# Kernel tuning notes

Measured on AMD Instinct MI355X. Metric: run time of the kernel, lower is better.

## Reference

```python
"""One layer of a conditioned hybrid streaming-encoder trunk (post-norm, DeepNorm scaling).

Inputs:  x (BATCH, SEQ, D_MODEL) float32 residual stream, c (BATCH, D_MODEL) float32 per-sequence
         conditioning vector, plus per-layer parameters stacked on a leading DEPTH axis.
Output:  (BATCH, SEQ, D_MODEL) float32.

Per layer:
  token-mixing sub-layer: h = adaLN(x; c); one combined input projection partitioned into
    [S5 input | diff-attn q | diff-attn k | diff-attn v | gate_ssm | gate_attn];
    branch A = S5 complex-diagonal SSM (associative scan) + GELU/GLU, branch B = chunk-causal
    differential attention (NoPE); each branch projected to D_MODEL, merged by per-channel
    sigmoid gates, one output projection; x <- LN(alpha*x + gate_c * out).
  channel sub-layer: h = adaLN(x; c); convolutional GLU (causal depthwise conv width 3 on the gate
    half before SiLU); x <- LN(alpha*x + gate_c * out).
"""
import math
import jax, jax.numpy as jnp
from jax import lax

D_MODEL = 1024
BATCH = 16
SEQ = 4096
DEPTH = 1

CHUNK = 64
Q_BLOCK = 128
ATT_HEADS = 8
ATT_HEAD_DIM = 64
ATT_V_DIM = 2 * ATT_HEAD_DIM
ATT_QK_WIDTH = 2 * ATT_HEADS * ATT_HEAD_DIM
ATT_V_WIDTH = ATT_HEADS * ATT_V_DIM
SSM_GROUP = 16
SSM_WIDTH = D_MODEL
SSM_GROUPS = SSM_WIDTH // SSM_GROUP
SSM_STATE = 64
DT_MIN = 1e-3
DT_MAX = 1e-1
D_FF = 2816
CONV_W = 3
IN_WIDTH = SSM_WIDTH + 2 * ATT_QK_WIDTH + ATT_V_WIDTH + 2 * D_MODEL
DEEPNORM_ALPHA = (2.0 * DEPTH) ** 0.25
DEEPNORM_BETA = (8.0 * DEPTH) ** -0.25
LN_EPS = 1e-5
RMS_EPS = 1e-5


def _layernorm(x):
    xf = x.astype(jnp.float32)
    mu = jnp.mean(xf, axis=-1, keepdims=True)
    var = jnp.mean(jnp.square(xf - mu), axis=-1, keepdims=True)
    return ((xf - mu) * lax.rsqrt(var + LN_EPS)).astype(x.dtype)


def _cmul(ar, ai, br, bi):
    return ar * br - ai * bi, ar * bi + ai * br


def _s5_branch(u, lam_re, lam_im, log_dt, b_re, b_im, c_re, c_im, d_skip, w_glu, b_glu):
    bsz, seq, _ = u.shape
    ug = u.reshape(bsz, seq, SSM_GROUPS, SSM_GROUP)
    dt = jnp.exp(log_dt)[:, None]
    mag = jnp.exp(lam_re * dt)
    ab_re = mag * jnp.cos(lam_im * dt)
    ab_im = mag * jnp.sin(lam_im * dt)
    den = lam_re * lam_re + lam_im * lam_im
    nr = ab_re - 1.0
    ni = ab_im
    coef_re = (nr * lam_re + ni * lam_im) / den
    coef_im = (ni * lam_re - nr * lam_im) / den
    bb_re, bb_im = _cmul(coef_re[..., None], coef_im[..., None], b_re, b_im)
    bu_re = jnp.einsum('bsgc,gpc->bsgp', ug, bb_re)
    bu_im = jnp.einsum('bsgc,gpc->bsgp', ug, bb_im)
    a_re = jnp.broadcast_to(ab_re, (1, seq) + ab_re.shape)
    a_im = jnp.broadcast_to(ab_im, (1, seq) + ab_im.shape)

    def combine(left, right):
        a1r, a1i, b1r, b1i = left
        a2r, a2i, b2r, b2i = right
        ar, ai = _cmul(a2r, a2i, a1r, a1i)
        br, bi = _cmul(a2r, a2i, b1r, b1i)
        return ar, ai, br + b2r, bi + b2i

    _, _, s_re, s_im = lax.associative_scan(combine, (a_re, a_im, bu_re, bu_im), axis=1)
    y = jnp.einsum('bsgp,gcp->bsgc', s_re, c_re) - jnp.einsum('bsgp,gcp->bsgc', s_im, c_im)
    y = y.reshape(bsz, seq, SSM_WIDTH) + d_skip * u
    z = jax.nn.gelu(y)
    return z * jax.nn.sigmoid(z @ w_glu + b_glu)


def _diff_attention(q, k, v, lam, subln_g, lambda_init):
    bsz, seq = q.shape[0], q.shape[1]
    nb = seq // Q_BLOCK
    k1 = k[:, :, :, 0, :]
    k2 = k[:, :, :, 1, :]
    qb = q.reshape(bsz, nb, Q_BLOCK, ATT_HEADS, 2, ATT_HEAD_DIM).transpose(1, 0, 2, 3, 4, 5)
    key_chunk = jnp.arange(seq) // CHUNK
    scale = ATT_HEAD_DIM ** -0.5

    def block(args):
        qi, i = args
        q_chunk = (i * Q_BLOCK + jnp.arange(Q_BLOCK)) // CHUNK
        mask = key_chunk[None, :] <= q_chunk[:, None]
        s1 = jnp.einsum('bqhd,bkhd->bhqk', qi[:, :, :, 0, :], k1).astype(jnp.float32) * scale
        s2 = jnp.einsum('bqhd,bkhd->bhqk', qi[:, :, :, 1, :], k2).astype(jnp.float32) * scale
        p1 = jax.nn.softmax(jnp.where(mask, s1, -jnp.inf), axis=-1)
        p2 = jax.nn.softmax(jnp.where(mask, s2, -jnp.inf), axis=-1)
        w = (p1 - lam * p2).astype(v.dtype)
        return jnp.einsum('bhqk,bkhe->bqhe', w, v)

    o = lax.map(block, (qb, jnp.arange(nb)))
    o = o.transpose(1, 0, 2, 3, 4).reshape(bsz, seq, ATT_HEADS, ATT_V_DIM)
    of = o.astype(jnp.float32)
    of = of * lax.rsqrt(jnp.mean(of * of, axis=-1, keepdims=True) + RMS_EPS)
    o = (of.astype(o.dtype) * subln_g) * (1.0 - lambda_init)
    return o.reshape(bsz, seq, ATT_V_WIDTH)


def setup_inputs(seed: int = 0) -> dict:
    key = jax.random.key(seed)
    ks = jax.random.split(key, 40)
    f32 = jnp.float32
    L, D, G, P = DEPTH, D_MODEL, SSM_GROUPS, SSM_STATE

    def nrm(k, shape, std):
        return std * jax.random.normal(k, shape, f32)

    n = jnp.arange(P, dtype=f32)
    return {
        "x": nrm(ks[0], (BATCH, SEQ, D), 1.0),
        "c": nrm(ks[1], (BATCH, D), 1.0),
        "w_mod": nrm(ks[2], (L, D, 6 * D), 0.5 * D ** -0.5),
        "b_mod": nrm(ks[3], (L, 6 * D), 0.02),
        "w_in": nrm(ks[4], (L, D, IN_WIDTH), D ** -0.5),
        "ssm_lambda_re": -0.5 + nrm(ks[5], (L, G, P), 0.01),
        "ssm_lambda_im": math.pi * n + nrm(ks[6], (L, G, P), 0.01),
        "ssm_log_dt": jax.random.uniform(ks[7], (L, G), f32, math.log(DT_MIN), math.log(DT_MAX)),
        "ssm_b_re": nrm(ks[8], (L, G, P, SSM_GROUP), (2.0 * SSM_GROUP) ** -0.5),
        "ssm_b_im": nrm(ks[9], (L, G, P, SSM_GROUP), (2.0 * SSM_GROUP) ** -0.5),
        "ssm_c_re": nrm(ks[10], (L, G, SSM_GROUP, P), (2.0 * P) ** -0.5),
        "ssm_c_im": nrm(ks[11], (L, G, SSM_GROUP, P), (2.0 * P) ** -0.5),
        "ssm_d": nrm(ks[12], (L, SSM_WIDTH), 1.0),
        "ssm_w_glu": nrm(ks[13], (L, SSM_WIDTH, SSM_WIDTH), SSM_WIDTH ** -0.5),
        "ssm_b_glu": nrm(ks[14], (L, SSM_WIDTH), 0.02),
        "att_lambda_q1": nrm(ks[15], (L, ATT_HEAD_DIM), 0.1),
        "att_lambda_k1": nrm(ks[16], (L, ATT_HEAD_DIM), 0.1),
        "att_lambda_q2": nrm(ks[17], (L, ATT_HEAD_DIM), 0.1),
        "att_lambda_k2": nrm(ks[18], (L, ATT_HEAD_DIM), 0.1),
        "att_subln_g": 1.0 + nrm(ks[19], (L, ATT_V_DIM), 0.02),
        "w_branch_ssm": nrm(ks[20], (L, SSM_WIDTH, D), SSM_WIDTH ** -0.5),
        "w_branch_att": nrm(ks[21], (L, ATT_V_WIDTH, D), ATT_V_WIDTH ** -0.5),
        "w_out": nrm(ks[22], (L, D, D), DEEPNORM_BETA * D ** -0.5),
        "ln1_g": 1.0 + nrm(ks[23], (L, D), 0.02),
        "ln1_b": nrm(ks[24], (L, D), 0.02),
        "w_up": nrm(ks[25], (L, D, 2 * D_FF), D ** -0.5),
        "conv_w": nrm(ks[26], (L, CONV_W, 1, D_FF), CONV_W ** -0.5),
        "conv_b": nrm(ks[27], (L, D_FF), 0.02),
        "w_down": nrm(ks[28], (L, D_FF, D), DEEPNORM_BETA * D_FF ** -0.5),
        "ln2_g": 1.0 + nrm(ks[29], (L, D), 0.02),
        "ln2_b": nrm(ks[30], (L, D), 0.02),
    }


def reference(x, c, w_mod, b_mod, w_in, ssm_lambda_re, ssm_lambda_im, ssm_log_dt, ssm_b_re, ssm_b_im,
              ssm_c_re, ssm_c_im, ssm_d, ssm_w_glu, ssm_b_glu, att_lambda_q1, att_lambda_k1,
              att_lambda_q2, att_lambda_k2, att_subln_g, w_branch_ssm, w_branch_att, w_out,
              ln1_g, ln1_b, w_up, conv_w, conv_b, w_down, ln2_g, ln2_b):
    bsz, seq, _ = x.shape
    cond = jax.nn.silu(c)
    splits = [SSM_WIDTH, SSM_WIDTH + ATT_QK_WIDTH, SSM_WIDTH + 2 * ATT_QK_WIDTH,
              SSM_WIDTH + 2 * ATT_QK_WIDTH + ATT_V_WIDTH,
              SSM_WIDTH + 2 * ATT_QK_WIDTH + ATT_V_WIDTH + D_MODEL]
    for l in range(DEPTH):
        lambda_init = 0.8 - 0.6 * math.exp(-0.3 * l)
        mod = (cond @ w_mod[l] + b_mod[l])[:, None, :]
        sh1, sc1, g1, sh2, sc2, g2 = jnp.split(mod, 6, axis=-1)

        h = _layernorm(x) * (1.0 + sc1) + sh1
        proj = h @ w_in[l]
        u, q, k, v, gs, ga = jnp.split(proj, splits, axis=-1)
        y_ssm = _s5_branch(u, ssm_lambda_re[l], ssm_lambda_im[l], ssm_log_dt[l], ssm_b_re[l],
                           ssm_b_im[l], ssm_c_re[l], ssm_c_im[l], ssm_d[l], ssm_w_glu[l], ssm_b_glu[l])
        lq1 = att_lambda_q1[l].astype(jnp.float32)
        lk1 = att_lambda_k1[l].astype(jnp.float32)
        lq2 = att_lambda_q2[l].astype(jnp.float32)
        lk2 = att_lambda_k2[l].astype(jnp.float32)
        lam = jnp.exp(jnp.sum(lq1 * lk1)) - jnp.exp(jnp.sum(lq2 * lk2)) + lambda_init
        y_att = _diff_attention(q.reshape(bsz, seq, ATT_HEADS, 2, ATT_HEAD_DIM),
                                k.reshape(bsz, seq, ATT_HEADS, 2, ATT_HEAD_DIM),
                                v.reshape(bsz, seq, ATT_HEADS, ATT_V_DIM),
                                lam, att_subln_g[l], lambda_init)
        merged = (jax.nn.sigmoid(gs) * (y_ssm @ w_branch_ssm[l])
                  + jax.nn.sigmoid(ga) * (y_att @ w_branch_att[l]))
        out = merged @ w_out[l]
        x = _layernorm(DEEPNORM_ALPHA * x + g1 * out) * ln1_g[l] + ln1_b[l]

        h2 = _layernorm(x) * (1.0 + sc2) + sh2
        a, val = jnp.split(h2 @ w_up[l], 2, axis=-1)
        a = lax.conv_general_dilated(a, conv_w[l], window_strides=(1,), padding=[(CONV_W - 1, 0)],
                                     dimension_numbers=('NWC', 'WIO', 'NWC'),
                                     feature_group_count=D_FF) + conv_b[l]
        f = (jax.nn.silu(a) * val) @ w_down[l]
        x = _layernorm(DEEPNORM_ALPHA * x + g2 * f) * ln2_g[l] + ln2_b[l]
    return x
```

## Files before the change

kernel.hip:

```cpp
#include <hip/hip_runtime.h>
#include <hip/hip_cooperative_groups.h>
#include <cstdio>
#include <cstdint>
namespace cg = cooperative_groups;
namespace pg8 {
#define PG8_LAS __attribute__((address_space(3)))
typedef unsigned short bf16_t;
typedef short bf16x8 __attribute__((ext_vector_type(8)));
typedef float f32x4 __attribute__((ext_vector_type(4)));
typedef unsigned u32x4 __attribute__((ext_vector_type(4)));
constexpr int BM = 256, BK = 64, HALF = 128, HTB = HALF * BK * 2  , STAGE_BYTES = 8 * HTB, NXCD = 8, WGM = 8;

__host__ __device__ __forceinline__ int lds_byte(int r, int c) { const int st = (r >> 4) * 2 + (c >> 5), rr = r & 15, cc = c & 31, ob = rr * 64 + cc * 2; return st * 1024 + (ob ^ (((ob >> 9) & 1) << 5)); }
__host__ __device__ __forceinline__ void stage_rc(int b, int& R, int& C) { const int st = b / 1024, sb = b % 1024, swz = sb ^ (((sb >> 9) & 1) << 5); R = (st >> 1) * 16 + swz / 64; C = (st & 1) * 32 + (swz % 64) / 2; }
__host__ __device__ __forceinline__ int perm32(int rho) { const int n = rho >> 4, i = rho & 15; return 8 * (i >> 2) + 4 * n + (i & 3); }

struct Unit { int pm, pn; };
struct Gemm { const bf16_t* A; const bf16_t* Bt; int lda, ldb, K; };

struct StaticOrder {
    int nM, nN, nwg, G, c;
    __host__ __device__ void init(int M, int N, int G_, int c_) { nM = M / BM; nN = N / BM; nwg = nM * nN; G = G_; c = c_; }
    __host__ __device__ bool next(int i, Unit& u) const {
        const long L = (long)i * G + c; if (L >= nwg) return false;
        int wgid = (int)L; { const int q = nwg / NXCD, r = nwg % NXCD, xcd = wgid % NXCD, off = wgid / NXCD; wgid = (xcd < r ? xcd * (q + 1) : r * (q + 1) + (xcd - r) * q) + off; }
        const int nig = WGM * nN, gid = wgid / nig, fm = gid * WGM, gsz = (nM - fm) < WGM ? (nM - fm) : WGM;
        u.pm = fm + ((wgid % nig) % gsz); u.pn = (wgid % nig) / gsz; return true;
    }
    __device__ __forceinline__ void a_ready(const Unit&) const {}
    __device__ __forceinline__ void done(const Unit&) const {}
};

__device__ __forceinline__ unsigned cvt_pk_bf16(float lo, float hi) { unsigned r; asm volatile("v_cvt_pk_bf16_f32 %0, %1, %2" : "=v"(r) : "v"(lo), "v"(hi)); return r; }

__device__ __forceinline__ float bf_lo(unsigned u) { return __uint_as_float(u << 16); }
__device__ __forceinline__ float bf_hi(unsigned u) { return __uint_as_float(u & 0xffff0000u); }
__device__ __forceinline__ float sigmoidf_fast(float x) { return __builtin_amdgcn_rcpf(1.0f + __expf(-x)); }
__device__ __forceinline__ void unpack8(const u32x4 w, float (&f)[8]) { f[0] = bf_lo(w.x); f[1] = bf_hi(w.x); f[2] = bf_lo(w.y); f[3] = bf_hi(w.y); f[4] = bf_lo(w.z); f[5] = bf_hi(w.z); f[6] = bf_lo(w.w); f[7] = bf_hi(w.w); }
enum { EP_PROJ = 0, EP_GLU = 1, EP_BS = 2, EP_BA = 3, EP_OUT = 4, EP_UP = 5, EP_DOWN = 6 };
template <int MODE> struct Epi {
    static constexpr bool PERM = (MODE != EP_OUT && MODE != EP_DOWN), AFTER_DRAIN = false;
    bf16_t* O; int ldo;
    const bf16_t* X1; int ldx1;
    const bf16_t* X2; int ldx2;
    const float* bias;
    float* F; const float* R; const float* gate; float alpha;
    float qscale;
    __device__ __forceinline__ void operator()(const f32x4 (&acc)[2][2][4][2], const Unit& u, int wr, int wc, int fr, int fq) const {
        if constexpr (PERM) {
            const int row0 = u.pm * BM + wr * 64 + fr, col0 = u.pn * BM + wc * 32 + 8 * fq;
            float sc = 1.f; if (MODE == EP_PROJ) { const int colt = u.pn * BM; if (colt >= 1024 && colt < 2048) sc = qscale; }
            float bv[2][8];
            if (MODE == EP_GLU) {
#pragma unroll
                for (int bj = 0; bj < 2; ++bj) { const f32x4 b0 = *(const f32x4*)(bias + col0 + bj * HALF), b1 = *(const f32x4*)(bias + col0 + bj * HALF + 4);
                    bv[bj][0] = b0[0]; bv[bj][1] = b0[1]; bv[bj][2] = b0[2]; bv[bj][3] = b0[3]; bv[bj][4] = b1[0]; bv[bj][5] = b1[1]; bv[bj][6] = b1[2]; bv[bj][7] = b1[3]; }
            }
#pragma unroll
            for (int ai = 0; ai < 2; ++ai)
#pragma unroll
                for (int m = 0; m < 4; ++m) {
                    const size_t row = (size_t)(row0 + ai * HALF + m * 16);
#pragma unroll
                    for (int bj = 0; bj < 2; ++bj) {
                        const int col = col0 + bj * HALF;
                        float v[8];
#pragma unroll
                        for (int j = 0; j < 4; ++j) { v[j] = acc[ai][bj][m][0][j]; v[4 + j] = acc[ai][bj][m][1][j]; }
                        if (MODE == EP_PROJ) {
#pragma unroll
                            for (int j = 0; j < 8; ++j) v[j] *= sc;
                        }
                        if (MODE == EP_GLU) {
                            float z[8]; unpack8(*(const u32x4*)(X1 + row * ldx1 + col), z);
#pragma unroll
                            for (int j = 0; j < 8; ++j) v[j] = z[j] * sigmoidf_fast(v[j] + bv[bj][j]);
                        }
                        if (MODE == EP_BS) {
                            float gt[8]; unpack8(*(const u32x4*)(X1 + row * ldx1 + col), gt);
#pragma unroll
                            for (int j = 0; j < 8; ++j) v[j] = sigmoidf_fast(gt[j]) * v[j];
                        }
                        if (MODE == EP_BA) {
                            float gt[8], m1[8]; unpack8(*(const u32x4*)(X1 + row * ldx1 + col), gt); unpack8(*(const u32x4*)(X2 + row * ldx2 + col), m1);
#pragma unroll
                            for (int j = 0; j < 8; ++j) v[j] = m1[j] + sigmoidf_fast(gt[j]) * v[j];
                        }
                        u32x4 w; w.x = cvt_pk_bf16(v[0], v[1]); w.y = cvt_pk_bf16(v[2], v[3]); w.z = cvt_pk_bf16(v[4], v[5]); w.w = cvt_pk_bf16(v[6], v[7]);
                        *(u32x4*)(O + row * ldo + col) = w;
                    }
                    asm volatile("" ::: "memory");
                }
        } else {
            const int row0 = u.pm * BM + wr * 64 + fr, col0 = u.pn * BM + wc * 32 + 4 * fq;
            const float* gp = gate + (size_t)((u.pm * BM) >> 12) * 6144;
            f32x4 gv[2][2];
#pragma unroll
            for (int bj = 0; bj < 2; ++bj)
#pragma unroll
                for (int n = 0; n < 2; ++n) gv[bj][n] = *(const f32x4*)(gp + col0 + bj * HALF + n * 16);
#pragma unroll
            for (int ai = 0; ai < 2; ++ai)
#pragma unroll
                for (int m = 0; m < 4; ++m) {
                    const size_t off = (size_t)(row0 + ai * HALF + m * 16) * 1024 + col0;
#pragma unroll
                    for (int bj = 0; bj < 2; ++bj)
#pragma unroll
                        for (int n = 0; n < 2; ++n) { const f32x4 rs = *(const f32x4*)(R + off + bj * HALF + n * 16);
                            *(f32x4*)(F + off + bj * HALF + n * 16) = rs * alpha + gv[bj][n] * acc[ai][bj][m][n]; }
                    asm volatile("" ::: "memory");
                }
        }
    }
};

template <class Epi, class Sched, bool ALIGN_EPI = false, bool SP2 = false>
__device__ __forceinline__ void gemm_phase(PG8_LAS unsigned char* lds, const Gemm g, const Sched& S, const Epi& E) {
    int tid_ = threadIdx.x; asm volatile("" : "+v"(tid_)); const int tid = tid_, wid = __builtin_amdgcn_readfirstlane(tid >> 6), lane = tid & 63, wr = wid >> 2, wc = wid & 3, fr = lane & 15, fq = lane >> 4;
    const int K = g.K, nt = K / BK;
    unsigned voffA[2], voffB[2];
#pragma unroll
    for (int i = 0; i < 2; ++i) { int R, C; stage_rc(tid * 16 + i * 8192, R, C); const int Rb = Epi::PERM ? ((R & ~31) + perm32(R & 31)) : R;
        voffA[i] = (unsigned)(R * g.lda + C) * 2u; voffB[i] = (unsigned)(Rb * g.ldb + C) * 2u; }
    const size_t kstep = (size_t)(BK * 2);
    const size_t hstepA = (size_t)HALF * g.lda * 2, hstepB = (size_t)HALF * g.ldb * 2;
    const size_t tstepA = 2 * hstepA, tstepB = 2 * hstepB;
    const unsigned ldsw = (unsigned)wid * 1024u;
    const int aoff = lds_byte(wr * 64 + fr, fq * 8), boff = lds_byte(wc * 32 + fr, fq * 8);
#define PG8_SA(b, h) (((b) * 2 + (h)) * HTB)
#define PG8_SB(b, h) ((4 + (b) * 2 + (h)) * HTB)
// ... 359 lines not shown
__device__ __forceinline__ float bfl(unsigned u) { return __uint_as_float(u << 16); }
__device__ __forceinline__ float bfh(unsigned u) { return __uint_as_float(u & 0xffff0000u); }
__device__ __forceinline__ float wave_sum(float v) {
#pragma unroll
    for (int o = 1; o < 64; o <<= 1) v += __shfl_xor(v, o);
    return v;
}
__device__ __forceinline__ float sigm(float x) { return 1.0f / (1.0f + __expf(-x)); }

struct Args { const float* in[31]; float* out; unsigned char* ws; };
typedef const Args __attribute__((address_space(4)))* KArgs;
__device__ __forceinline__ KArgs kargs() { unsigned long long p = (unsigned long long)__builtin_amdgcn_kernarg_segment_ptr(); asm volatile("" : "+s"(p)); return (KArgs)p; }

typedef GAS unsigned gu32;
#define XB_TMO      128
#define XB_XCNT(j)  (256  + 64 * (j))
#define XB_XSUB(j)  (1280 + 64 * (j))
#define XB_XGEN(j)  (2304 + 64 * (j))
#define XB_TOP      3328
#define XB_TOPGEN   3392
#define XCD_BAR_WORDS 3456
#define XB_SPIN_CAP (1u << 18)

__device__ __forceinline__ unsigned xb_ld(unsigned* p)              { return __hip_atomic_load(p, __ATOMIC_RELAXED, __HIP_MEMORY_SCOPE_AGENT); }
__device__ __forceinline__ unsigned xb_add(unsigned* p, unsigned v) { return __hip_atomic_fetch_add(p, v, __ATOMIC_RELAXED, __HIP_MEMORY_SCOPE_AGENT); }
__device__ __forceinline__ unsigned xb_xcc_id() { return (unsigned)__builtin_amdgcn_s_getreg((3 << 11) | 20) & 0xFu; }
#define XB_SPIN(cond, bar) do { unsigned _sp = 0; while (cond) { __builtin_amdgcn_s_sleep(1); \
    if ((++_sp & 255u) == 0u) { if (xb_ld(&(bar)[XB_TMO])) break; if (_sp > XB_SPIN_CAP) { atomicAdd(&(bar)[XB_TMO], 1u); break; } } } } while (0)

struct XcdBarrier {
    unsigned* bar; unsigned x;
    volatile LAS unsigned* st;
};

__device__ __forceinline__ XcdBarrier xcd_barrier_post(unsigned* bar, volatile LAS unsigned* st) {
    XcdBarrier b; b.bar = bar; b.x = xb_xcc_id(); b.st = st;
    if (threadIdx.x == 0) (void)xb_add(&bar[XB_XCNT(b.x)], 1u);
    return b;
}
__device__ __forceinline__ void xcd_barrier_complete(unsigned* bar, unsigned x, unsigned& nloc, unsigned& nx) {
    const unsigned G = gridDim.x * gridDim.y * gridDim.z;
    unsigned sum, cnt, mine, sp = 0u;
    for (;;) {
        sum = 0u; cnt = 0u; mine = 0u;
#pragma unroll
        for (unsigned j = 0; j < 16; ++j) { const unsigned c = xb_ld(&bar[XB_XCNT(j)]); sum += c; cnt += (c > 0u) ? 1u : 0u; mine = (j == x) ? c : mine; }
        if (sum == G) break;
        __builtin_amdgcn_s_sleep(1);
        if ((++sp & 255u) == 0u) { if (xb_ld(&bar[XB_TMO])) break; if (sp > XB_SPIN_CAP) { atomicAdd(&bar[XB_TMO], 1u); break; } }
    }
    nloc = mine > 0u ? mine : 1u; nx = cnt > 0u ? cnt : 1u;
}

__device__ __forceinline__ void xcd_barrier(const XcdBarrier& b) {
    asm volatile("s_waitcnt vmcnt(0)" ::: "memory");
    __syncthreads();
    if (threadIdx.x == 0) {
        unsigned* bar = b.bar;
        __builtin_amdgcn_s_waitcnt(0);
        unsigned nloc = b.st[0], nx = b.st[1];
        if (nloc == 0u) { xcd_barrier_complete(bar, b.x, nloc, nx); b.st[0] = nloc; b.st[1] = nx; }
        const unsigned old = xb_add(&bar[XB_XSUB(b.x)], 1u);
        const unsigned gen = old / nloc;
        if (old + 1u == (gen + 1u) * nloc) {
            __builtin_amdgcn_fence(__ATOMIC_RELEASE, "agent");
            asm volatile("s_waitcnt vmcnt(0)" ::: "memory");
            const unsigned og = xb_add(&bar[XB_TOP], 1u);
            const unsigned tg = og / nx;
            if (og + 1u == (tg + 1u) * nx) xb_add(&bar[XB_TOPGEN], 1u);
            else XB_SPIN(xb_ld(&bar[XB_TOPGEN]) == tg, bar);
            __builtin_amdgcn_fence(__ATOMIC_ACQUIRE, "agent");
            xb_add(&bar[XB_XGEN(b.x)], 1u);
            asm volatile("s_waitcnt vmcnt(0)" ::: "memory");
        } else {
            XB_SPIN(xb_ld(&bar[XB_XGEN(b.x)]) == gen, bar);
            __builtin_amdgcn_fence(__ATOMIC_ACQUIRE, "agent");
            asm volatile("s_waitcnt vmcnt(0)" ::: "memory");
        }
    }
    __syncthreads();
}


__device__ __forceinline__ void p0_transpose_item(const float* W, int K, int N, bf16* WT, LAS float* scr, int item, int lane) {
    const int nblk = N / 32, kb = item / nblk, nb = item % nblk, k0 = 64 * kb, n0 = 32 * nb;
#pragma unroll 8
    for (int i = 0; i < 32; ++i) { const int kk = 2 * i + (lane >> 5); scr[kk * 33 + (lane & 31)] = W[(size_t)(k0 + kk) * N + n0 + (lane & 31)]; }
    LDS_WAIT(); asm volatile("" ::: "memory");
    const int c = lane & 7;
#pragma unroll
    for (int j = 0; j < 4; ++j) { const int n = (lane >> 3) + 8 * j; const LAS float* s = scr + (8 * c) * 33 + n;
        v4u o; o.x = pk2(s[0 * 33], s[1 * 33]); o.y = pk2(s[2 * 33], s[3 * 33]); o.z = pk2(s[4 * 33], s[5 * 33]); o.w = pk2(s[6 * 33], s[7 * 33]);
        *(v4u*)(WT + (size_t)(n0 + n) * K + k0 + 8 * c) = o; }
    LDS_WAIT(); asm volatile("" ::: "memory");
}

__device__ __forceinline__ void p0_mod_item(const float* c, const float* w_mod, const float* b_mod, float* part, int item, int lane) {
    const int cgp = item % 96, ks = item / 96, col = cgp * 64 + lane;
    float acc[16];
#pragma unroll
    for (int b = 0; b < 16; ++b) acc[b] = 0.f;
    for (int kk = 0; kk < 64; ++kk) {
        const int k = ks * 64 + kk;
        const float w = w_mod[(size_t)k * INW + col];
#pragma unroll
        for (int b = 0; b < 16; ++b) { const float cv = c[b * D + k]; acc[b] += (cv * sigm(cv)) * w; }
    }
    const float bm = (ks == 0) ? b_mod[col] : 0.f;
#pragma unroll
    for (int b = 0; b < 16; ++b) part[((size_t)ks * 16 + b) * INW + col] = acc[b] + bm;
}


__device__ __forceinline__ void ldrow(const float* p, int lane, f32x4 (&v)[4]) { const f32x4* xr = (const f32x4*)p + lane;
#pragma unroll
    for (int j = 0; j < 4; ++j) v[j] = xr[64 * j]; }
__device__ __forceinline__ void row_stats2(const f32x4 (&a)[4], const f32x4 (&b)[4], float& ma, float& ra, float& mb, float& rb) {
    float sa = 0.f, qa = 0.f, sb = 0.f, qb = 0.f;
#pragma unroll
    for (int j = 0; j < 4; ++j) { sa += (a[j].x + a[j].y) + (a[j].z + a[j].w); qa += (a[j].x * a[j].x + a[j].y * a[j].y) + (a[j].z * a[j].z + a[j].w * a[j].w);
                                  sb += (b[j].x + b[j].y) + (b[j].z + b[j].w); qb += (b[j].x * b[j].x + b[j].y * b[j].y) + (b[j].z * b[j].z + b[j].w * b[j].w); }
#pragma unroll
    for (int o = 1; o < 64; o <<= 1) { sa += __shfl_xor(sa, o); qa += __shfl_xor(qa, o); sb += __shfl_xor(sb, o); qb += __shfl_xor(qb, o); }
    ma = sa * (1.f / D); mb = sb * (1.f / D);
    ra = 1.f / sqrtf(fmaxf(qa * (1.f / D) - ma * ma, 0.f) + LN_EPS); rb = 1.f / sqrtf(fmaxf(qb * (1.f / D) - mb * mb, 0.f) + LN_EPS);
}
__device__ __forceinline__ void st_bf16row(bf16* orow, int lane, const f32x4 (&y)[4]) { v2u* o8 = (v2u*)orow + lane;
#pragma unroll
    for (int j = 0; j < 4; ++j) { v2u w; w.x = pk2(y[j].x, y[j].y); w.y = pk2(y[j].z, y[j].w); o8[64 * j] = w; } }
template <int MODE> __device__ __forceinline__ void ln_pass(const float* src, float* dstf, bf16* dsth, const float* g, const float* bta, const float* mod, int sh_off, int sc_off, int gw, int NGW, int lane) {
    f32x4 ca[4], cb[4], na[4], nb[4];
    int m = gw;
    if (m < M) { ldrow(src + (size_t)m * D, lane, ca); ldrow(src + (size_t)(m + NGW) * D, lane, cb); }
    for (; m < M; m += 2 * NGW) {
        const int mn = m + 2 * NGW;
        if (mn < M) { ldrow(src + (size_t)mn * D, lane, na); ldrow(src + (size_t)(mn + NGW) * D, lane, nb); }
        float ma, ra, mb, rb; row_stats2(ca, cb, ma, ra, mb, rb);
        if (MODE == 0) {
            const float* moda = mod + (size_t)(m >> 12) * INW; const float* modb = mod + (size_t)((m + NGW) >> 12) * INW;
#pragma unroll
            for (int j = 0; j < 4; ++j) { const f32x4 sca = ((const f32x4*)(moda + sc_off))[lane + 64 * j], sha = ((const f32x4*)(moda + sh_off))[lane + 64 * j];
                                          const f32x4 scb = ((const f32x4*)(modb + sc_off))[lane + 64 * j], shb = ((const f32x4*)(modb + sh_off))[lane + 64 * j];
                ca[j] = (ca[j] - ma) * ra * (sca + 1.0f) + sha; cb[j] = (cb[j] - mb) * rb * (scb + 1.0f) + shb; }
            st_bf16row(dsth + (size_t)m * D, lane, ca); st_bf16row(dsth + (size_t)(m + NGW) * D, lane, cb);
        } else {
#pragma unroll
            for (int j = 0; j < 4; ++j) { const f32x4 gg = ((const f32x4*)g)[lane + 64 * j], bb = ((const f32x4*)bta)[lane + 64 * j];
                ca[j] = (ca[j] - ma) * ra * gg + bb; cb[j] = (cb[j] - mb) * rb * gg + bb;
                ((f32x4*)(dstf + (size_t)m * D))[lane + 64 * j] = ca[j]; ((f32x4*)(dstf + (size_t)(m + NGW) * D))[lane + 64 * j] = cb[j]; }
            if (MODE == 1) {
                row_stats2(ca, cb, ma, ra, mb, rb);
                const float* moda = mod + (size_t)(m >> 12) * INW; const float* modb = mod + (size_t)((m + NGW) >> 12) * INW;
#pragma unroll
                for (int j = 0; j < 4; ++j) { const f32x4 sca = ((const f32x4*)(moda + sc_off))[lane + 64 * j], sha = ((const f32x4*)(moda + sh_off))[lane + 64 * j];
                                              const f32x4 scb = ((const f32x4*)(modb + sc_off))[lane + 64 * j], shb = ((const f32x4*)(modb + sh_off))[lane + 64 * j];
                    ca[j] = (ca[j] - ma) * ra * (sca + 1.0f) + sha; cb[j] = (cb[j] - mb) * rb * (scb + 1.0f) + shb; }
                st_bf16row(dsth + (size_t)m * D, lane, ca); st_bf16row(dsth + (size_t)(m + NGW) * D, lane, cb);
            }
        }
#pragma unroll
        for (int j = 0; j < 4; ++j) { ca[j] = na[j]; cb[j] = nb[j]; }
    }
}

__device__ __forceinline__ float gelu_tanh(float x) {
    const float u = 0.7978845608028654f * (x + 0.044715f * x * x * x);
    return x * __builtin_amdgcn_rcpf(1.0f + __expf(-2.0f * u));
}
__device__ __forceinline__ bf16x8 pack8(const float (&f)[8]) {
    v4u w; w.x = pk2(f[0], f[1]); w.y = pk2(f[2], f[3]); w.z = pk2(f[4], f[5]); w.w = pk2(f[6], f[7]); return __builtin_bit_cast(bf16x8, w);
}

__device__ __forceinline__ void ssm_item(KArgs a, int g, int bp, LAS unsigned char* wl, int lane) {
    const float* lam_re = a->in[5]; const float* lam_im = a->in[6]; const float* log_dt = a->in[7];
    const float* b_re = a->in[8]; const float* b_im = a->in[9]; const float* c_re = a->in[10]; const float* c_im = a->in[11]; const float* dsk = a->in[12];
    const bf16* proj = (const bf16*)(a->ws + WS_PROJ); bf16* zb = (bf16*)(a->ws + WS_HB);
// ... 52 lines not shown
            sr[0] = nr0; si[0] = ni0; sr[1] = nr1; si[1] = ni1;
            v2u w; w.x = pk2(nr0, ni0); w.y = pk2(nr1, ni1);
            *(LAS v2u*)(wrow + t * 272) = w;
        }
        LDS_WAIT(); asm volatile("" ::: "memory");
#pragma unroll
        for (int be = 0; be < 2; ++be) {
            f32x4 y = {0.f, 0.f, 0.f, 0.f};
#pragma unroll
            for (int s = 0; s < 4; ++s) { const bf16x8 sa = *(const LAS bf16x8*)(rrow + be * 16 * 272 + 64 * s); y = __builtin_amdgcn_mfma_f32_16x16x32_bf16(sa, cfr[s], y, 0, 0, 0); }
            y = __builtin_amdgcn_mfma_f32_16x16x32_bf16(be ? u1 : u0, dfr, y, 0, 0, 0);
#pragma unroll
            for (int q = 0; q < 4; ++q) zo[((size_t)be * T + t0 + q) * D] = (bf16)pk2(gelu_tanh(y[q]), 0.f);
        }
        LDS_WAIT(); asm volatile("" ::: "memory");
    }
}

struct YRow { v4u a0, a1, b0, b1; };
__device__ __forceinline__ void yatt_load(const bf16* orow, int lane, YRow& r) {
    const int hh = lane >> 3, e0 = (lane & 7) * 16;
    const bf16* p1 = orow + (4 * hh + (e0 >> 6)) * 64 + (e0 & 63);
    r.a0 = *(const v4u*)(p1); r.a1 = *(const v4u*)(p1 + 8); r.b0 = *(const v4u*)(p1 + 128); r.b1 = *(const v4u*)(p1 + 136);
}
__device__ __forceinline__ void yatt_fin(const YRow& r, bf16* yrow, const float (&sg)[16], float lam, int lane) {
    const int hh = lane >> 3, e0 = (lane & 7) * 16;
    float o[16];
#pragma unroll
    for (int i = 0; i < 2; ++i) { const v4u a = i ? r.a1 : r.a0, b = i ? r.b1 : r.b0;
        o[8 * i + 0] = bfl(a.x) - lam * bfl(b.x); o[8 * i + 1] = bfh(a.x) - lam * bfh(b.x); o[8 * i + 2] = bfl(a.y) - lam * bfl(b.y); o[8 * i + 3] = bfh(a.y) - lam * bfh(b.y);
        o[8 * i + 4] = bfl(a.z) - lam * bfl(b.z); o[8 * i + 5] = bfh(a.z) - lam * bfh(b.z); o[8 * i + 6] = bfl(a.w) - lam * bfl(b.w); o[8 * i + 7] = bfh(a.w) - lam * bfh(b.w); }
    float ss = 0.f;
#pragma unroll
    for (int j = 0; j < 16; ++j) ss += o[j] * o[j];
    ss += __shfl_xor(ss, 1); ss += __shfl_xor(ss, 2); ss += __shfl_xor(ss, 4);
    const float rs = 1.f / sqrtf(ss * (1.f / 128.f) + RMS_EPS) * (1.0f - LAMBDA_INIT);
    float y[16];
#pragma unroll
    for (int j = 0; j < 16; ++j) y[j] = o[j] * rs * sg[j];
    v4u w0, w1; w0.x = pk2(y[0], y[1]); w0.y = pk2(y[2], y[3]); w0.z = pk2(y[4], y[5]); w0.w = pk2(y[6], y[7]); w1.x = pk2(y[8], y[9]); w1.y = pk2(y[10], y[11]); w1.z = pk2(y[12], y[13]); w1.w = pk2(y[14], y[15]);
    *(v4u*)(yrow + hh * 128 + e0) = w0; *(v4u*)(yrow + hh * 128 + e0 + 8) = w1;
}
__device__ __forceinline__ void yatt_pass(const bf16* OBp, bf16* PROJp, const float* subg, float lam, int gw, int NGW, int lane) {
    float sg[16];
#pragma unroll
    for (int j = 0; j < 16; ++j) sg[j] = subg[(lane & 7) * 16 + j];
    YRow c0, c1, c2, c3, n0, n1, n2, n3;
    int m = gw;
    if (m < M) { yatt_load(OBp + (size_t)m * 2048, lane, c0); yatt_load(OBp + (size_t)(m + NGW) * 2048, lane, c1); yatt_load(OBp + (size_t)(m + 2 * NGW) * 2048, lane, c2); yatt_load(OBp + (size_t)(m + 3 * NGW) * 2048, lane, c3); }
    for (; m < M; m += 4 * NGW) {
        const int mn = m + 4 * NGW;
        if (mn < M) { yatt_load(OBp + (size_t)mn * 2048, lane, n0); yatt_load(OBp + (size_t)(mn + NGW) * 2048, lane, n1); yatt_load(OBp + (size_t)(mn + 2 * NGW) * 2048, lane, n2); yatt_load(OBp + (size_t)(mn + 3 * NGW) * 2048, lane, n3); }
        yatt_fin(c0, PROJp + (size_t)m * INW + 1024, sg, lam, lane); yatt_fin(c1, PROJp + (size_t)(m + NGW) * INW + 1024, sg, lam, lane);
        yatt_fin(c2, PROJp + (size_t)(m + 2 * NGW) * INW + 1024, sg, lam, lane); yatt_fin(c3, PROJp + (size_t)(m + 3 * NGW) * INW + 1024, sg, lam, lane);
        c0 = n0; c1 = n1; c2 = n2; c3 = n3;
    }
}

__device__ __forceinline__ void up8(const v4u p, float (&f)[8]) { f[0] = bfl(p.x); f[1] = bfh(p.x); f[2] = bfl(p.y); f[3] = bfh(p.y); f[4] = bfl(p.z); f[5] = bfh(p.z); f[6] = bfl(p.w); f[7] = bfh(p.w); }
__device__ __forceinline__ void conv_item(bf16* proj, const float* cw, const float* cb, int item) {
    const int cc = item % (FF / 8), rr = item / (FF / 8), f0 = cc * 8, t0 = rr * 8;
    bf16* base = proj + (size_t)t0 * INW + f0;
    v4u pa[10], pv[8];
    const bool first = (t0 & (T - 1)) == 0;
    const v4u zero4 = {0u, 0u, 0u, 0u};
    pa[0] = first ? zero4 : *(const v4u*)(base - 2 * (size_t)INW); pa[1] = first ? zero4 : *(const v4u*)(base - (size_t)INW);
#pragma unroll
    for (int i = 0; i < 8; ++i) { pa[2 + i] = *(const v4u*)(base + (size_t)i * INW); pv[i] = *(const v4u*)(base + (size_t)i * INW + FF); }
    float w0[8], w1[8], w2[8], bb[8];
#pragma unroll
    for (int j = 0; j < 8; ++j) { w0[j] = cw[f0 + j]; w1[j] = cw[FF + f0 + j]; w2[j] = cw[2 * FF + f0 + j]; bb[j] = cb[f0 + j]; }
    float am2[8], am1[8];
    up8(pa[0], am2); up8(pa[1], am1);
#pragma unroll
    for (int i = 0; i < 8; ++i) {
        float a0[8], vv[8], o[8]; up8(pa[2 + i], a0); up8(pv[i], vv);
#pragma unroll
        for (int j = 0; j < 8; ++j) { const float cv = w0[j] * am2[j] + w1[j] * am1[j] + w2[j] * a0[j] + bb[j]; o[j] = cv * __builtin_amdgcn_rcpf(1.0f + __expf(-cv)) * vv[j]; am2[j] = am1[j]; am1[j] = a0[j]; }
        v4u w; w.x = pk2(o[0], o[1]); w.y = pk2(o[2], o[3]); w.z = pk2(o[4], o[5]); w.w = pk2(o[6], o[7]);
        *(v4u*)(base + (size_t)i * INW + FF) = w;
    }
}

__global__ void __launch_bounds__(NTHREADS, 2) mk_fwd(Args args) {
    extern __shared__ __attribute__((aligned(16))) unsigned char lds[];
    cg::grid_group grid = cg::this_grid();
    LAS unsigned char* L = (LAS unsigned char*)lds;
    const int tid = threadIdx.x, lane = tid & 63, wave = __builtin_amdgcn_readfirstlane(tid >> 6);
    const int G = gridDim.x, bx = blockIdx.x;
    const int vcu = (G % 8 == 0) ? (bx % 8) * (G / 8) + bx / 8 : bx;
    const int gw = vcu * NWAVES + wave, NGW = G * NWAVES;
    unsigned char* ws = kargs()->ws;
    bf16* WinT = (bf16*)(ws + WS_WIN); bf16* WgluT = (bf16*)(ws + WS_WGLU); bf16* WbsT = (bf16*)(ws + WS_WBS); bf16* WbaT = (bf16*)(ws + WS_WBA);
    bf16* WoutT = (bf16*)(ws + WS_WOUT); bf16* WupT = (bf16*)(ws + WS_WUP); bf16* WdownT = (bf16*)(ws + WS_WDOWN);
    bf16* PROJ = (bf16*)(ws + WS_PROJ); bf16* HB = (bf16*)(ws + WS_HB);
    float* MODP = (float*)(ws + WS_MODP); float* MOD = (float*)(ws + WS_MOD);
    float* OUT = kargs()->out; bf16* OB = (bf16*)kargs()->out;
#define GSYNC_CG() do { __builtin_amdgcn_fence(__ATOMIC_RELEASE, "agent"); grid.sync(); __builtin_amdgcn_fence(__ATOMIC_ACQUIRE, "agent"); } while (0)
#define GSYNC() xcd_barrier(bar)
    for (int u = tid; u < (LDS_BYTES - LDSCTL_OFF) / 4; u += NTHREADS) ((LAS unsigned*)(L + LDSCTL_OFF))[u] = 0u;
    __syncthreads();
    const XcdBarrier bar = xcd_barrier_post((unsigned*)(ws + WS_CTL) + CW_BAR, (volatile LAS unsigned*)(L + MISC_OFF) + 8);

    {
        LAS float* scr = (LAS float*)(L + wave * 16384);
        constexpr int I_IN = (D / 64) * (INW / 32), I_SQ = (D / 64) * (D / 32), I_UP = (D / 64) * (2 * FF / 32), I_DN = (FF / 64) * (D / 32);
        constexpr int NITEMS = I_IN + 4 * I_SQ + I_UP + I_DN;
        for (int it = gw; it < NITEMS; it += NGW) {
            int r = it;
            if (r < I_IN) { p0_transpose_item(kargs()->in[4], D, INW, WinT, scr, r, lane); continue; } r -= I_IN;
            if (r < I_SQ) { p0_transpose_item(kargs()->in[13], D, D, WgluT, scr, r, lane); continue; } r -= I_SQ;
            if (r < I_SQ) { p0_transpose_item(kargs()->in[20], D, D, WbsT, scr, r, lane); continue; } r -= I_SQ;
            if (r < I_SQ) { p0_transpose_item(kargs()->in[21], D, D, WbaT, scr, r, lane); continue; } r -= I_SQ;
            if (r < I_SQ) { p0_transpose_item(kargs()->in[22], D, D, WoutT, scr, r, lane); continue; } r -= I_SQ;
            if (r < I_UP) { p0_transpose_item(kargs()->in[25], D, 2 * FF, WupT, scr, r, lane); continue; } r -= I_UP;
            p0_transpose_item(kargs()->in[28], FF, D, WdownT, scr, r, lane);
        }
        for (int it = gw; it < 96 * 16; it += NGW) p0_mod_item(kargs()->in[1], kargs()->in[2], kargs()->in[3], MODP, it, lane);
    }
    GSYNC_CG();
    for (int i = bx * NTHREADS + tid; i < 16 * INW; i += G * NTHREADS) { float s = 0.f;
#pragma unroll
        for (int ks = 0; ks < 16; ++ks) s += MODP[(size_t)ks * 16 * INW + i];
        MOD[i] = s; }
    GSYNC();
    ln_pass<0>(kargs()->in[0], nullptr, HB, nullptr, nullptr, MOD, 0, D, gw, NGW, lane);
    GSYNC();
    {
        pg8::Gemm g{HB, WinT, D, D, D}; pg8::StaticOrder S; S.init(M, INW, G, bx);
        pg8::Epi<pg8::EP_PROJ> E{}; E.O = PROJ; E.ldo = INW; E.qscale = attn_body::C2;
        pg8::gemm_phase<pg8::Epi<pg8::EP_PROJ>, pg8::StaticOrder, true, true>(L, g, S, E);
    }
    GSYNC();
    {
        if (bx < 64) {
            ssm_item(kargs(), (bx * 8 + wave) >> 3, (bx * 8 + wave) & 7, L + wave * 16384, lane);
            __syncthreads();
        }
        unsigned* qctr = (unsigned*)(ws + WS_CTL) + CW_QUEUE;
        volatile LAS unsigned* qw = (volatile LAS unsigned*)(L + MISC_OFF) + 16;
        const int xcc = (int)(xb_xcc_id() & 7u);
        for (int s = 0; s < 8; ++s) {
            const int xq = (xcc + s) & 7;
            for (;;) {
                if (tid == 0) qw[0] = __hip_atomic_fetch_add(qctr + 64 * xq, 1u, __ATOMIC_RELAXED, __HIP_MEMORY_SCOPE_AGENT);
                __syncthreads();
                const int idx = __builtin_amdgcn_readfirstlane((int)qw[0]);
                __syncthreads();
                if (idx >= 1024) break;
                const int gp = idx >> 6, within = idx & 63, qb = 15 - (within >> 2), sub = within & 3, vh = sub & 1;
                const int gidx = xq + 8 * (2 * gp + (sub >> 1)), b = gidx >> 4, hm = gidx & 15;
                attn_body::attn_unit<8>(b, hm, 2 * (hm >> 1) + vh, 2 * hm + vh, qb, (const attn_body::bf16*)(PROJ + 1024), (const attn_body::bf16*)(PROJ + 2048), (const attn_body::bf16*)(PROJ + 3072), (attn_body::bf16*)OB, (char*)lds);
            }
        }
    }
    GSYNC();
    {
        float lam;
        { const float v1 = kargs()->in[15][lane] * kargs()->in[16][lane], v2 = kargs()->in[17][lane] * kargs()->in[18][lane];
          lam = expf(wave_sum(v1)) - expf(wave_sum(v2)) + LAMBDA_INIT; }
        yatt_pass(OB, PROJ, kargs()->in[19], lam, gw, NGW, lane);
        pg8::Gemm g{HB, WgluT, D, D, D}; pg8::StaticOrder S; S.init(M, D, G, bx);
        pg8::Epi<pg8::EP_GLU> E{}; E.O = PROJ; E.ldo = INW; E.X1 = HB; E.ldx1 = D; E.bias = kargs()->in[14];
        pg8::gemm_phase<pg8::Epi<pg8::EP_GLU>, pg8::StaticOrder, true, true>(L, g, S, E);
    }
    GSYNC();
    {
        pg8::Gemm g{PROJ, WbsT, INW, D, D}; pg8::StaticOrder S; S.init(M, D, G, bx);
        pg8::Epi<pg8::EP_BS> E{}; E.O = PROJ + 2048; E.ldo = INW; E.X1 = PROJ + 4096; E.ldx1 = INW;
        pg8::gemm_phase<pg8::Epi<pg8::EP_BS>, pg8::StaticOrder, true, true>(L, g, S, E);
    }
    {
        pg8::Gemm g{PROJ + 1024, WbaT, INW, D, D}; pg8::StaticOrder S; S.init(M, D, G, bx);
        pg8::Epi<pg8::EP_BA> E{}; E.O = PROJ + 3072; E.ldo = INW; E.X1 = PROJ + 5120; E.ldx1 = INW; E.X2 = PROJ + 2048; E.ldx2 = INW;
        pg8::gemm_phase<pg8::Epi<pg8::EP_BA>, pg8::StaticOrder, true, true>(L, g, S, E);
    }
    GSYNC();
    {
        pg8::Gemm g{PROJ + 3072, WoutT, INW, D, D}; pg8::StaticOrder S; S.init(M, D, G, bx);
        pg8::Epi<pg8::EP_OUT> E{}; E.F = OUT; E.R = kargs()->in[0]; E.gate = MOD + 2 * D; E.alpha = DN_ALPHA;
        pg8::gemm_phase<pg8::Epi<pg8::EP_OUT>, pg8::StaticOrder, true, true>(L, g, S, E);
    }
    GSYNC();
    ln_pass<1>(OUT, OUT, HB, kargs()->in[23], kargs()->in[24], MOD, 3 * D, 4 * D, gw, NGW, lane);
    GSYNC();
    {
        pg8::Gemm g{HB, WupT, D, D, D}; pg8::StaticOrder S; S.init(M, 2 * FF, G, bx);
        pg8::Epi<pg8::EP_UP> E{}; E.O = PROJ; E.ldo = INW;
        pg8::gemm_phase<pg8::Epi<pg8::EP_UP>, pg8::StaticOrder, true, true>(L, g, S, E);
    }
    GSYNC();
    for (int it = bx * NTHREADS + tid; it < (M / 8) * (FF / 8); it += G * NTHREADS) conv_item(PROJ, kargs()->in[26], kargs()->in[27], it);
    GSYNC();
    {
        pg8::Gemm g{PROJ + FF, WdownT, INW, FF, FF}; pg8::StaticOrder S; S.init(M, D, G, bx);
        pg8::Epi<pg8::EP_DOWN> E{}; E.F = OUT; E.R = OUT; E.gate = MOD + 5 * D; E.alpha = DN_ALPHA;
        pg8::gemm_phase<pg8::Epi<pg8::EP_DOWN>, pg8::StaticOrder, true, true>(L, g, S, E);
    }
    GSYNC();
    ln_pass<2>(OUT, OUT, nullptr, kargs()->in[29], kargs()->in[30], nullptr, 0, 0, gw, NGW, lane);
}

extern "C" void kernel_launch(void* const* d_in, const int* in_sizes, int n_in, void* d_out, int out_size, void* d_ws, size_t ws_size, hipStream_t stream) {
    static int grid = 0;
    if (grid == 0) {
        if (n_in != 31 || in_sizes[0] != M * D || out_size != M * D || ws_size < WS_END) { fprintf(stderr, "kernel_launch: unexpected shapes (n_in %d, in0 %d, out %d, ws %zu); nothing launched\n", n_in, n_in > 0 ? in_sizes[0] : -1, out_size, ws_size); grid = -1; return; }
        int dev = 0, cus = 0, per_cu = 0;
        if (hipGetDevice(&dev) != hipSuccess || hipDeviceGetAttribute(&cus, hipDeviceAttributeMultiprocessorCount, dev) != hipSuccess) { grid = -1; return; }
        if (hipFuncSetAttribute((const void*)mk_fwd, hipFuncAttributeMaxDynamicSharedMemorySize, LDS_BYTES) != hipSuccess) { fprintf(stderr, "kernel_launch: hipFuncSetAttribute failed\n"); grid = -1; return; }
        if (hipOccupancyMaxActiveBlocksPerMultiprocessor(&per_cu, (const void*)mk_fwd, NTHREADS, LDS_BYTES) != hipSuccess || per_cu < 1) { fprintf(stderr, "kernel_launch: occupancy query says %d\n", per_cu); per_cu = 1; }
        (void)hipGetLastError();
        grid = cus * per_cu;
    }
    if (grid < 0) return;
    if (hipMemsetAsync((char*)d_ws + WS_CTL, 0, CTL_ZERO_BYTES, stream) != hipSuccess) { fprintf(stderr, "kernel_launch: memset failed\n"); return; }
    Args a{};
    for (int i = 0; i < 31; ++i) a.in[i] = (const float*)d_in[i];
    a.out = (float*)d_out; a.ws = (unsigned char*)d_ws;
    void* kargs[] = {&a};
    hipError_t e = hipLaunchCooperativeKernel((const void*)mk_fwd, dim3(grid), dim3(NTHREADS), kargs, LDS_BYTES, stream);
    if (e != hipSuccess) fprintf(stderr, "kernel_launch: cooperative launch failed: %s (grid %d)\n", hipGetErrorString(e), grid);
}
```

Baseline: 4.931 ms.

## Fuse causal depthwise conv and SiLU-GLU into up-projection GEMM epilogue

Permutes the rows of the transposed up-projection weight so each accumulator fragment holds the gate (A) and value (V) columns for the same channels side by side. The GEMM epilogue then computes the width-3 causal conv through cross-lane shuffles, applies SiLU times V, and writes the gated bf16 result straight into a compact FF-wide buffer. Rows at 64-row strip boundaries, which need neighbours from other fragments, are saved to small side buffers and finished by a lighter fix-up pass. This drops the full write and re-read of the 2*FF-wide up-projection output and leaves the down-projection GEMM reading an FF-stride input. The price is a heavier epilogue with more shuffles and an extra boundary pass.

```diff
diff --git a/kernel.hip b/kernel.hip
--- a/kernel.hip
+++ b/kernel.hip
@@ -37,7 +37,7 @@
 __device__ __forceinline__ float bf_hi(unsigned u) { return __uint_as_float(u & 0xffff0000u); }
 __device__ __forceinline__ float sigmoidf_fast(float x) { return __builtin_amdgcn_rcpf(1.0f + __expf(-x)); }
 __device__ __forceinline__ void unpack8(const u32x4 w, float (&f)[8]) { f[0] = bf_lo(w.x); f[1] = bf_hi(w.x); f[2] = bf_lo(w.y); f[3] = bf_hi(w.y); f[4] = bf_lo(w.z); f[5] = bf_hi(w.z); f[6] = bf_lo(w.w); f[7] = bf_hi(w.w); }
-enum { EP_PROJ = 0, EP_GLU = 1, EP_BS = 2, EP_BA = 3, EP_OUT = 4, EP_UP = 5, EP_DOWN = 6 };
+enum { EP_PROJ = 0, EP_GLU = 1, EP_BS = 2, EP_BA = 3, EP_OUT = 4, EP_UP = 5, EP_DOWN = 6, EP_UPC = 7 };
 template <int MODE> struct Epi {
     static constexpr bool PERM = (MODE != EP_OUT && MODE != EP_DOWN), AFTER_DRAIN = false;
     bf16_t* O; int ldo;
@@ -46,7 +46,49 @@
     const float* bias;
     float* F; const float* R; const float* gate; float alpha;
     float qscale;
+    bf16_t* S0; bf16_t* S1; bf16_t* S2; const float* cw; const float* cb;
     __device__ __forceinline__ void operator()(const f32x4 (&acc)[2][2][4][2], const Unit& u, int wr, int wc, int fr, int fq) const {
+        if constexpr (MODE == EP_UPC) {
+            constexpr int FFc = 2816;
+            const int lane_ = (int)(threadIdx.x & 63);
+            const int src1 = (lane_ & 48) | ((fr + 15) & 15), src2 = (lane_ & 48) | ((fr + 14) & 15);
+            const int row0 = u.pm * BM + wr * 64 + fr, fb0 = u.pn * 128 + wc * 16 + 4 * fq;
+            f32x4 w0v[2], w1v[2], w2v[2], cbv[2];
+#pragma unroll
+            for (int bj = 0; bj < 2; ++bj) { w0v[bj] = *(const f32x4*)(cw + fb0 + bj * 64); w1v[bj] = *(const f32x4*)(cw + FFc + fb0 + bj * 64); w2v[bj] = *(const f32x4*)(cw + 2 * FFc + fb0 + bj * 64); cbv[bj] = *(const f32x4*)(cb + fb0 + bj * 64); }
+#pragma unroll
+            for (int ai = 0; ai < 2; ++ai)
+#pragma unroll
+                for (int m = 0; m < 4; ++m) {
+                    const int row = row0 + ai * HALF + m * 16; const int strip = row >> 6;
+#pragma unroll
+                    for (int bj = 0; bj < 2; ++bj) {
+                        const int fb = fb0 + bj * 64;
+                        const f32x4 A = acc[ai][bj][m][0], V = acc[ai][bj][m][1];
+                        const f32x4 Ap = acc[ai][bj][m > 0 ? m - 1 : 0][0];
+                        float g[4];
+#pragma unroll
+                        for (int i = 0; i < 4; ++i) {
+                            const float c1 = __shfl(A[i], src1), c2 = __shfl(A[i], src2);
+                            float p1 = c1, p2 = c2;
+                            if (m > 0) { const float d1 = __shfl(Ap[i], src1), d2 = __shfl(Ap[i], src2); p1 = (fr >= 1) ? c1 : d1; p2 = (fr >= 2) ? c2 : d2; }
+                            const float cv = w0v[bj][i] * p2 + w1v[bj][i] * p1 + w2v[bj][i] * A[i] + cbv[bj][i];
+                            g[i] = cv * sigmoidf_fast(cv) * V[i];
+                        }
+                        typedef unsigned u32x2 __attribute__((ext_vector_type(2)));
+                        if (m == 0 && fr < 2) {
+                            u32x2 wa; wa.x = cvt_pk_bf16(A[0], A[1]); wa.y = cvt_pk_bf16(A[2], A[3]);
+                            u32x2 wv; wv.x = cvt_pk_bf16(V[0], V[1]); wv.y = cvt_pk_bf16(V[2], V[3]);
+                            *(u32x2*)(S0 + ((size_t)strip * 2 + fr) * FFc + fb) = wa; *(u32x2*)(S1 + ((size_t)strip * 2 + fr) * FFc + fb) = wv;
+                        } else {
+                            u32x2 wg; wg.x = cvt_pk_bf16(g[0], g[1]); wg.y = cvt_pk_bf16(g[2], g[3]);
+                            *(u32x2*)(O + (size_t)row * ldo + fb) = wg;
+                        }
+                        if (m == 3 && fr >= 14) { u32x2 wa; wa.x = cvt_pk_bf16(A[0], A[1]); wa.y = cvt_pk_bf16(A[2], A[3]); *(u32x2*)(S2 + ((size_t)strip * 2 + (fr - 14)) * FFc + fb) = wa; }
+                    }
+                    asm volatile("" ::: "memory");
+                }
+        } else
         if constexpr (PERM) {
             const int row0 = u.pm * BM + wr * 64 + fr, col0 = u.pn * BM + wc * 32 + 8 * fq;
             float sc = 1.f; if (MODE == EP_PROJ) { const int colt = u.pn * BM; if (colt >= 1024 && colt < 2048) sc = qscale; }
@@ -572,7 +614,7 @@
 }
 
 
-__device__ __forceinline__ void p0_transpose_item(const float* W, int K, int N, bf16* WT, LAS float* scr, int item, int lane) {
+template <bool UPPERM = false> __device__ __forceinline__ void p0_transpose_item(const float* W, int K, int N, bf16* WT, LAS float* scr, int item, int lane) {
     const int nblk = N / 32, kb = item / nblk, nb = item % nblk, k0 = 64 * kb, n0 = 32 * nb;
 #pragma unroll 8
     for (int i = 0; i < 32; ++i) { const int kk = 2 * i + (lane >> 5); scr[kk * 33 + (lane & 31)] = W[(size_t)(k0 + kk) * N + n0 + (lane & 31)]; }
@@ -581,7 +623,8 @@
 #pragma unroll
     for (int j = 0; j < 4; ++j) { const int n = (lane >> 3) + 8 * j; const LAS float* s = scr + (8 * c) * 33 + n;
         v4u o; o.x = pk2(s[0 * 33], s[1 * 33]); o.y = pk2(s[2 * 33], s[3 * 33]); o.z = pk2(s[4 * 33], s[5 * 33]); o.w = pk2(s[6 * 33], s[7 * 33]);
-        *(v4u*)(WT + (size_t)(n0 + n) * K + k0 + 8 * c) = o; }
+        int dr = n0 + n; if (UPPERM) { const int f = dr >= FF ? dr - FF : dr; dr = 8 * (f >> 2) + (dr >= FF ? 4 : 0) + (f & 3); }
+        *(v4u*)(WT + (size_t)dr * K + k0 + 8 * c) = o; }
     LDS_WAIT(); asm volatile("" ::: "memory");
 }
 
@@ -800,6 +843,22 @@
     }
 }
 
+__device__ __forceinline__ void convfix_item(bf16* Gb, const bf16* S0, const bf16* S1, const bf16* S2, const float* cw, const float* cb, int item) {
+    const int cc = item % (FF / 8), sj = item / (FF / 8), j = sj & 1, s = sj >> 1, f0 = cc * 8;
+    const bool first = (s & 63) == 0;
+    const v4u z4 = {0u, 0u, 0u, 0u};
+    const v4u l62 = first ? z4 : *(const v4u*)(S2 + ((size_t)(s - 1) * 2 + 0) * FF + f0), l63 = first ? z4 : *(const v4u*)(S2 + ((size_t)(s - 1) * 2 + 1) * FF + f0);
+    const v4u a0 = *(const v4u*)(S0 + ((size_t)s * 2 + 0) * FF + f0), a1 = *(const v4u*)(S0 + ((size_t)s * 2 + 1) * FF + f0);
+    const v4u vv = *(const v4u*)(S1 + ((size_t)s * 2 + j) * FF + f0);
+    float pm2[8], pm1[8], ac[8], vf[8], o[8];
+    if (j == 0) { up8(l62, pm2); up8(l63, pm1); up8(a0, ac); } else { up8(l63, pm2); up8(a0, pm1); up8(a1, ac); }
+    up8(vv, vf);
+#pragma unroll
+    for (int q = 0; q < 8; ++q) { const float cv = cw[f0 + q] * pm2[q] + cw[FF + f0 + q] * pm1[q] + cw[2 * FF + f0 + q] * ac[q] + cb[f0 + q]; o[q] = cv * __builtin_amdgcn_rcpf(1.0f + __expf(-cv)) * vf[q]; }
+    v4u w; w.x = pk2(o[0], o[1]); w.y = pk2(o[2], o[3]); w.z = pk2(o[4], o[5]); w.w = pk2(o[6], o[7]);
+    *(v4u*)(Gb + ((size_t)s * 64 + j) * FF + f0) = w;
+}
+
 __global__ void __launch_bounds__(NTHREADS, 2) mk_fwd(Args args) {
     extern __shared__ __attribute__((aligned(16))) unsigned char lds[];
     cg::grid_group grid = cg::this_grid();
@@ -831,7 +890,7 @@
             if (r < I_SQ) { p0_transpose_item(kargs()->in[20], D, D, WbsT, scr, r, lane); continue; } r -= I_SQ;
             if (r < I_SQ) { p0_transpose_item(kargs()->in[21], D, D, WbaT, scr, r, lane); continue; } r -= I_SQ;
             if (r < I_SQ) { p0_transpose_item(kargs()->in[22], D, D, WoutT, scr, r, lane); continue; } r -= I_SQ;
-            if (r < I_UP) { p0_transpose_item(kargs()->in[25], D, 2 * FF, WupT, scr, r, lane); continue; } r -= I_UP;
+            if (r < I_UP) { p0_transpose_item<true>(kargs()->in[25], D, 2 * FF, WupT, scr, r, lane); continue; } r -= I_UP;
             p0_transpose_item(kargs()->in[28], FF, D, WdownT, scr, r, lane);
         }
         for (int it = gw; it < 96 * 16; it += NGW) p0_mod_item(kargs()->in[1], kargs()->in[2], kargs()->in[3], MODP, it, lane);
@@ -902,16 +961,17 @@
     GSYNC();
     ln_pass<1>(OUT, OUT, HB, kargs()->in[23], kargs()->in[24], MOD, 3 * D, 4 * D, gw, NGW, lane);
     GSYNC();
+    bf16* GB = PROJ; bf16* SB0 = (bf16*)(ws + WS_PROJ + 416 * MiB); bf16* SB1 = (bf16*)(ws + WS_PROJ + 432 * MiB); bf16* SB2 = (bf16*)(ws + WS_PROJ + 448 * MiB);
     {
         pg8::Gemm g{HB, WupT, D, D, D}; pg8::StaticOrder S; S.init(M, 2 * FF, G, bx);
-        pg8::Epi<pg8::EP_UP> E{}; E.O = PROJ; E.ldo = INW;
-        pg8::gemm_phase<pg8::Epi<pg8::EP_UP>, pg8::StaticOrder, true, true>(L, g, S, E);
+        pg8::Epi<pg8::EP_UPC> E{}; E.O = GB; E.ldo = FF; E.S0 = SB0; E.S1 = SB1; E.S2 = SB2; E.cw = kargs()->in[26]; E.cb = kargs()->in[27];
+        pg8::gemm_phase<pg8::Epi<pg8::EP_UPC>, pg8::StaticOrder, true, true>(L, g, S, E);
     }
     GSYNC();
-    for (int it = bx * NTHREADS + tid; it < (M / 8) * (FF / 8); it += G * NTHREADS) conv_item(PROJ, kargs()->in[26], kargs()->in[27], it);
+    for (int it = bx * NTHREADS + tid; it < (M / 64) * 2 * (FF / 8); it += G * NTHREADS) convfix_item(GB, SB0, SB1, SB2, kargs()->in[26], kargs()->in[27], it);
     GSYNC();
     {
-        pg8::Gemm g{PROJ + FF, WdownT, INW, FF, FF}; pg8::StaticOrder S; S.init(M, D, G, bx);
+        pg8::Gemm g{GB, WdownT, FF, FF, FF}; pg8::StaticOrder S; S.init(M, D, G, bx);
         pg8::Epi<pg8::EP_DOWN> E{}; E.F = OUT; E.R = OUT; E.gate = MOD + 5 * D; E.alpha = DN_ALPHA;
         pg8::gemm_phase<pg8::Epi<pg8::EP_DOWN>, pg8::StaticOrder, true, true>(L, g, S, E);
     }
```

New measurement: 4.739 ms. -3.9%, faster.
